# Optimization experiments

Measured on AMD Instinct MI355X. Metric: run time of the kernel, lower is better.

## Reference

```python
import jax, jax.numpy as jnp
from jax import lax
import numpy as np

D_MODEL = 1024
BATCH = 2
SEQ = 8192
DEPTH = 4

BR_WIDTH = 512
N_BRANCH = 3
CONV_WIDTH = 3
HG_HEADS = 4
HG_DK = BR_WIDTH // HG_HEADS
HG_DV = BR_WIDTH // HG_HEADS
HG_CHUNK = 64
F_FLOOR = 1e-30
NSA_QHEADS = 8
NSA_KVHEADS = 2
NSA_GROUP = NSA_QHEADS // NSA_KVHEADS
NSA_HD = BR_WIDTH // NSA_QHEADS
CMP_BLOCK = 32
CMP_STRIDE = 16
CMP_HIDDEN = 256
SLC_BLOCK = 64
SLC_TOPK = 16
WINDOW = 512
Q_BLOCK = 128
ROPE_THETA = 10000.0
D_FF = 2816
N_FFN = 2
N_NORMS = 6
EPS = 1e-6
SEL_FORCE = 1e6
MASK_VALUE = -1e30
KV_COLS = NSA_KVHEADS * NSA_HD
IN_SIZES = (BR_WIDTH,) * 3 + (BR_WIDTH,) * 4 + (BR_WIDTH,) + (KV_COLS,) * 6 + (3 * NSA_QHEADS, N_BRANCH * D_MODEL)
IN_COLS = 3 * BR_WIDTH + 4 * BR_WIDTH + BR_WIDTH + 6 * KV_COLS + 3 * NSA_QHEADS + N_BRANCH * D_MODEL


def rmsnorm(x, g):
    x32 = x.astype(jnp.float32)
    y = x32 * lax.rsqrt(jnp.mean(x32 * x32, axis=-1, keepdims=True) + EPS)
    return (y * g.astype(jnp.float32)).astype(x.dtype)


def rope(x, positions):
    hd = x.shape[-1]
    half = hd // 2
    inv = ROPE_THETA ** (-jnp.arange(half, dtype=jnp.float32) * 2.0 / hd)
    ang = positions.astype(jnp.float32)[..., None] * inv
    cos = jnp.cos(ang)[:, :, None, :]
    sin = jnp.sin(ang)[:, :, None, :]
    x32 = x.astype(jnp.float32)
    x1, x2 = x32[..., :half], x32[..., half:]
    return jnp.concatenate([x1 * cos - x2 * sin, x2 * cos + x1 * sin], axis=-1).astype(x.dtype)


def masked_softmax(s, mask):
    s = jnp.where(mask, s.astype(jnp.float32), MASK_VALUE)
    m = jnp.max(s, axis=-1, keepdims=True)
    e = jnp.where(mask, jnp.exp(s - m), 0.0)
    d = jnp.sum(e, axis=-1, keepdims=True)
    return e / jnp.where(d > 0, d, 1.0)


def swiglu(h, wg, wu, wd):
    return (jax.nn.silu(h @ wg) * (h @ wu)) @ wd


def short_conv_mixer(b, c, xt, w):
    v = c * xt
    y = lax.conv_general_dilated(v, w[:, None, :].astype(v.dtype), window_strides=(1,),
                                 padding=[(CONV_WIDTH - 1, 0)],
                                 dimension_numbers=('NWC', 'WIO', 'NWC'),
                                 feature_group_count=BR_WIDTH)
    return b * y


def hgrn2_mixer(q, f_logit, i, g, lb, gnorm):
    B, S, _ = q.shape
    dt = q.dtype
    f32 = jnp.float32
    q = jax.nn.silu(q.astype(f32))
    z = f_logit.astype(f32)
    f = lb + (1.0 - lb) * jax.nn.sigmoid(z)
    log_f = jnp.log(jnp.maximum(f, F_FLOOR))
    k = (1.0 - lb) * jax.nn.sigmoid(-z)
    v = i.astype(f32)
    n = S // HG_CHUNK

    def chunks(a, d):
        return a.reshape(B, n, HG_CHUNK, HG_HEADS, d).transpose(1, 0, 3, 2, 4)

    tri = jnp.tril(jnp.ones((HG_CHUNK, HG_CHUNK), dtype=bool))[:, :, None]
    tri_f = tri.astype(f32)

    def step(state, xs):
        qc, kc, vc, lc = xs
        bcum = jnp.cumsum(lc, axis=2)
        diff = bcum[:, :, :, None, :] - bcum[:, :, None, :, :]
        decay = jnp.exp(jnp.where(tri, diff, 0.0)) * tri_f
        attn = jnp.einsum('bhtd,bhsd,bhtsd->bhts', qc, kc, decay)
        o = (jnp.einsum('bhts,bhsv->bhtv', attn, vc)
             + jnp.einsum('bhtd,bhdv->bhtv', qc * jnp.exp(bcum), state))
        b_last = bcum[:, :, -1]
        new_state = (jnp.exp(b_last)[..., None] * state
                     + jnp.einsum('bhsd,bhsv->bhdv', kc * jnp.exp(b_last[:, :, None] - bcum), vc))
        return new_state, o

    state0 = jnp.zeros((B, HG_HEADS, HG_DK, HG_DV), f32)
    _, o = lax.scan(step, state0, (chunks(q, HG_DK), chunks(k, HG_DK), chunks(v, HG_DV), chunks(log_f, HG_DK)))
    o = o.transpose(1, 0, 3, 2, 4).reshape(B, S, HG_HEADS, HG_DV)
    o = rmsnorm(o, gnorm) * jax.nn.silu(g.astype(f32).reshape(B, S, HG_HEADS, HG_DV))
    return o.reshape(B, S, BR_WIDTH).astype(dt)


def compress_blocks(k, pe, w1, w2):
    B, S, H, hd = k.shape
    ch = k.reshape(B, S // CMP_STRIDE, CMP_STRIDE, H, hd)
    blk = jnp.concatenate([ch[:, :-1], ch[:, 1:]], axis=2)
    blk = blk + pe[None, None, :, None, :].astype(blk.dtype)
    flat = blk.transpose(0, 1, 3, 2, 4).reshape(B, blk.shape[1], H, CMP_BLOCK * hd)
    return jax.nn.gelu(flat @ w1) @ w2


def nsa_mixer(q, kc, vc, ks, vs, kw, vw, gate_logits, positions, pe, w1, w2):
    B, S, _ = q.shape
    scale = NSA_HD ** -0.5
    q = rope(q.reshape(B, S, NSA_QHEADS, NSA_HD), positions).reshape(B, S, NSA_KVHEADS, NSA_GROUP, NSA_HD)
    kvr = lambda a: a.reshape(B, S, NSA_KVHEADS, NSA_HD)
    kc, ks, kw = rope(kvr(kc), positions), rope(kvr(ks), positions), rope(kvr(kw), positions)
    vc, vs, vw = kvr(vc), kvr(vs), kvr(vw)
    gates = jax.nn.sigmoid(gate_logits.reshape(B, S, NSA_KVHEADS, NSA_GROUP, 3))

    k_cmp = compress_blocks(kc, pe[0], w1[0], w2[0])
    v_cmp = compress_blocks(vc, pe[1], w1[1], w2[1])
    n_cmp = k_cmp.shape[1]
    cmp_start = jnp.arange(n_cmp) * CMP_STRIDE
    cmp_end = cmp_start + CMP_BLOCK - 1
    n_sel = S // SLC_BLOCK
    top_k = min(SLC_TOPK, n_sel)
    sel_start = jnp.arange(n_sel) * SLC_BLOCK
    overlap = ((cmp_start[:, None] < sel_start[None, :] + SLC_BLOCK)
               & (cmp_start[:, None] + CMP_BLOCK > sel_start[None, :])).astype(jnp.float32)
    ks_blk = ks.transpose(0, 2, 1, 3).reshape(B, NSA_KVHEADS, n_sel, SLC_BLOCK, NSA_HD)
    vs_blk = vs.transpose(0, 2, 1, 3).reshape(B, NSA_KVHEADS, n_sel, SLC_BLOCK, NSA_HD)
    gather = jax.vmap(jax.vmap(lambda blk, ix: blk[ix]))
    pad = ((0, 0), (WINDOW, 0), (0, 0), (0, 0))
    kw_pad, vw_pad = jnp.pad(kw, pad), jnp.pad(vw, pad)
    jsel = jnp.arange(n_sel)

    def block(qb_i):
        t0 = qb_i * Q_BLOCK
        qb = lax.dynamic_slice_in_dim(q, t0, Q_BLOCK, axis=1)
        gb = lax.dynamic_slice_in_dim(gates, t0, Q_BLOCK, axis=1)
        t = t0 + jnp.arange(Q_BLOCK)
        s = jnp.einsum('btkgd,bnkd->bkgtn', qb, k_cmp) * scale
        p_cmp = masked_softmax(s, cmp_end[None, :] <= t[:, None])
        o_cmp = jnp.einsum('bkgtn,bnkd->btkgd', p_cmp.astype(v_cmp.dtype), v_cmp)
        imp = jnp.einsum('bkgtn,nj->bktj', p_cmp, overlap)
        cur = t // SLC_BLOCK
        forced = (jsel[None] == 0) | (jsel[None] == cur[:, None]) | (jsel[None] == cur[:, None] - 1)
        score = jnp.where(forced, SEL_FORCE, jnp.where(sel_start[None] <= t[:, None], imp, -SEL_FORCE))
        _, idx = lax.top_k(score, top_k)
        k_sel = gather(ks_blk, idx)
        v_sel = gather(vs_blk, idx).reshape(B, NSA_KVHEADS, Q_BLOCK, top_k * SLC_BLOCK, NSA_HD)
        s = jnp.einsum('btkgd,bktnld->bkgtnl', qb, k_sel) * scale
        pos = idx[..., None] * SLC_BLOCK + jnp.arange(SLC_BLOCK)
        smask = (pos <= t[:, None, None])[:, :, None]
        p = masked_softmax(s.reshape(B, NSA_KVHEADS, NSA_GROUP, Q_BLOCK, top_k * SLC_BLOCK),
                           smask.reshape(B, NSA_KVHEADS, 1, Q_BLOCK, top_k * SLC_BLOCK))
        o_slc = jnp.einsum('bkgtm,bktmd->btkgd', p.astype(v_sel.dtype), v_sel)
        kwb = lax.dynamic_slice_in_dim(kw_pad, t0, Q_BLOCK + WINDOW, axis=1)
        vwb = lax.dynamic_slice_in_dim(vw_pad, t0, Q_BLOCK + WINDOW, axis=1)
        s_pos = t0 - WINDOW + jnp.arange(Q_BLOCK + WINDOW)
        wmask = (s_pos[None] <= t[:, None]) & (s_pos[None] > t[:, None] - WINDOW) & (s_pos[None] >= 0)
        s = jnp.einsum('btkgd,bskd->bkgts', qb, kwb) * scale
        p = masked_softmax(s, wmask)
        o_win = jnp.einsum('bkgts,bskd->btkgd', p.astype(vwb.dtype), vwb)
        o = gb[..., 0:1] * o_cmp + gb[..., 1:2] * o_slc + gb[..., 2:3] * o_win
        return o.reshape(B, Q_BLOCK, NSA_QHEADS * NSA_HD)

    out = lax.map(block, jnp.arange(S // Q_BLOCK))
    return out.transpose(1, 0, 2, 3).reshape(B, S, BR_WIDTH)


def hybrid_mixer(h, positions, w_in, conv_w, lb, gnorm, cmp_pe, cmp_w1, cmp_w2, w_branch, w_out):
    B, S, _ = h.shape
    u = h @ w_in
    split_pts = [int(v) for v in np.cumsum(IN_SIZES)[:-1]]
    (a_b, a_c, a_x, hq, hf, hi, hg, nq, nkc, nvc, nks, nvs, nkw, nvw, ngate, mgate) = jnp.split(u, split_pts, axis=-1)
    y_a = short_conv_mixer(a_b, a_c, a_x, conv_w)
    y_b = hgrn2_mixer(hq, hf, hi, hg, lb, gnorm)
    y_c = nsa_mixer(nq, nkc, nvc, nks, nvs, nkw, nvw, ngate, positions, cmp_pe, cmp_w1, cmp_w2)
    br = jnp.stack([y_a, y_b.astype(y_a.dtype), y_c.astype(y_a.dtype)], axis=2)
    proj = jnp.einsum('bsnw,nwd->bsnd', br, w_branch)
    g = jax.nn.sigmoid(mgate.reshape(B, S, N_BRANCH, D_MODEL))
    return jnp.sum(g * proj, axis=2) @ w_out


def setup_inputs(seed: int = 0) -> dict:
    key = jax.random.key(seed)
    ks = jax.random.split(key, 16)
    nrm = lambda k, shape, sc: jax.random.normal(k, shape, jnp.float32) * sc
    x = nrm(ks[0], (BATCH, SEQ, D_MODEL), 1.0)
    offset = jax.random.randint(ks[1], (BATCH, 1), 0, 1024, dtype=jnp.int32)
    positions = offset + jnp.arange(SEQ, dtype=jnp.int32)[None, :]
    hgrn_lb_logits = nrm(ks[2], (DEPTH, BR_WIDTH), 0.1)
    norm_gains = 1.0 + nrm(ks[3], (DEPTH, N_NORMS, D_MODEL), 0.05)
    w_ffn_gate = nrm(ks[4], (DEPTH, N_FFN, D_MODEL, D_FF), D_MODEL ** -0.5)
    w_ffn_up = nrm(ks[5], (DEPTH, N_FFN, D_MODEL, D_FF), D_MODEL ** -0.5)
    w_ffn_down = nrm(ks[6], (DEPTH, N_FFN, D_FF, D_MODEL), D_FF ** -0.5)
    w_in = nrm(ks[7], (DEPTH, D_MODEL, IN_COLS), D_MODEL ** -0.5)
    conv_w = nrm(ks[8], (DEPTH, CONV_WIDTH, BR_WIDTH), CONV_WIDTH ** -0.5)
    hgrn_gnorm = 1.0 + nrm(ks[9], (DEPTH, HG_DV), 0.05)
    cmp_pe = nrm(ks[10], (DEPTH, 2, CMP_BLOCK, NSA_HD), 0.1)
    cmp_w1 = nrm(ks[11], (DEPTH, 2, CMP_BLOCK * NSA_HD, CMP_HIDDEN), (CMP_BLOCK * NSA_HD) ** -0.5)
    cmp_w2 = nrm(ks[12], (DEPTH, 2, CMP_HIDDEN, NSA_HD), CMP_HIDDEN ** -0.5)
    w_branch = nrm(ks[13], (DEPTH, N_BRANCH, BR_WIDTH, D_MODEL), BR_WIDTH ** -0.5)
    w_out = nrm(ks[14], (DEPTH, D_MODEL, D_MODEL), D_MODEL ** -0.5)
    return {'x': x, 'positions': positions, 'hgrn_lb_logits': hgrn_lb_logits, 'norm_gains': norm_gains,
            'w_ffn_gate': w_ffn_gate, 'w_ffn_up': w_ffn_up, 'w_ffn_down': w_ffn_down, 'w_in': w_in,
            'conv_w': conv_w, 'hgrn_gnorm': hgrn_gnorm, 'cmp_pe': cmp_pe, 'cmp_w1': cmp_w1,
            'cmp_w2': cmp_w2, 'w_branch': w_branch, 'w_out': w_out}


def reference(x, positions, hgrn_lb_logits, norm_gains, w_ffn_gate, w_ffn_up, w_ffn_down, w_in,
# ... rest of the reference not shown
```

## Files before the change

kernel.hip:

```cpp
#include <hip/hip_runtime.h>
#include <hip/hip_cooperative_groups.h>
#include <cstdio>
namespace cg = cooperative_groups;

#define LAS __attribute__((address_space(3)))
typedef unsigned short u16;
typedef unsigned int u32;
typedef __attribute__((ext_vector_type(8))) short bf16x8;
typedef __attribute__((ext_vector_type(4))) short bf16x4;
typedef __attribute__((ext_vector_type(4))) float f32x4;

#define T_TOK 16384
#define SEQL 8192
#define DM 1024
#define DFF 2816
#define EPSN 1e-6f

#define W_GU0 0ul
#define W_D0 11534336ul
#define W_GU1 17301504ul
#define W_D1 28835840ul
#define W_IN 34603008ul
#define W_BR (W_IN + 16777216ul)
#define W_OUT (W_BR + 3145728ul)
// ... 311 lines not shown
          *(uint2*)(H + (size_t)(row0 + r) * DM + i * 256 + lane * 4) = o;
        }
    }
  }
}

__device__ __forceinline__ void phase_rope_table(const Params& p) {
  float2* cs = (float2*)(p.ws + OFF_ROPE);
  const size_t nth = (size_t)VGRID * 256;
  for (size_t e = (size_t)BIDX * 256 + TIDX; e < (size_t)T_TOK * 32; e += nth) {
    const int t = (int)(e >> 5), i = (int)(e & 31);
    const float inv = powf(10000.0f, -(float)i * (2.0f / 64.0f));
    const float ang = (float)p.pos[t] * inv;
    double rev = (double)ang * 0.15915494309189535;
    rev -= floor(rev);
    const float fr = (float)rev;
    cs[e] = make_float2(__builtin_amdgcn_cosf(fr), __builtin_amdgcn_sinf(fr));
  }
}

#define G8REGS_DECL uint4 R_a0, R_a1, R_a2, R_a3, R_b0, R_b1, R_b2, R_b3
#define G8REGS_PARAMS uint4& ra0, uint4& ra1, uint4& ra2, uint4& ra3, uint4& rb0, uint4& rb1, uint4& rb2, uint4& rb3
#define G8REGS_ARGS R_a0, R_a1, R_a2, R_a3, R_b0, R_b1, R_b2, R_b3
template <int MI, int NJ>
__device__ __forceinline__ void gemm8(f32x4 (&acc)[MI][NJ], G8REGS_PARAMS, bool pre, const u16* __restrict__ A, int lda,
                                      const u16* __restrict__ Bt, int ldb, int kbeg, int kend,
                                      int row0, int col0, int nrow0, int ncol0, int nkbeg, u16* smem, int tid) {
  const int lane = tid & 63, wave = tid >> 6;
  const int wm = wave >> 2, wn = wave & 3;
  constexpr int AROWS = 32 * MI;
  constexpr int BROWS = 64 * NJ;
  u16* sA = smem;
  u16* sB = smem + 2 * AROWS * 64;
  const int lrow = tid >> 3, lkc = tid & 7;
  const u16* Ag = A + (size_t)(row0 + lrow) * lda + kbeg + lkc * 8;
  const u16* Bg = Bt + (size_t)(col0 + lrow) * ldb + kbeg + lkc * 8;
  const size_t a64 = (size_t)64 * lda, b64 = (size_t)64 * ldb;
  const int nk = (kend - kbeg) >> 6;
  const long long nAoff = (long long)(nrow0 - row0) * lda + (nkbeg - kbeg);
  const long long nBoff = (long long)(ncol0 - col0) * ldb + (nkbeg - kbeg);
  u16* wa = sA + lrow * 64 + ((lkc ^ (lrow & 7)) * 8);
  u16* wb = sB + lrow * 64 + ((lkc ^ (lrow & 7)) * 8);
#define G8LOADP(ga_, gb_) do { \
    ra0 = *(const uint4*)(ga_); ra1 = *(const uint4*)((ga_) + a64); \
    if (MI == 8) { ra2 = *(const uint4*)((ga_) + 2 * a64); ra3 = *(const uint4*)((ga_) + 3 * a64); } \
    rb0 = *(const uint4*)(gb_); if (NJ >= 2) rb1 = *(const uint4*)((gb_) + b64); \
    if (NJ == 4) { rb2 = *(const uint4*)((gb_) + 2 * b64); rb3 = *(const uint4*)((gb_) + 3 * b64); } } while (0)
#define G8STORE(buf_) do { u16* wa_ = wa + (buf_) * AROWS * 64; u16* wb_ = wb + (buf_) * BROWS * 64; \
    *(uint4*)(wa_) = ra0; *(uint4*)(wa_ + 64 * 64) = ra1; \
    if (MI == 8) { *(uint4*)(wa_ + 128 * 64) = ra2; *(uint4*)(wa_ + 192 * 64) = ra3; } \
    *(uint4*)(wb_) = rb0; if (NJ >= 2) *(uint4*)(wb_ + 64 * 64) = rb1; \
    if (NJ == 4) { *(uint4*)(wb_ + 128 * 64) = rb2; *(uint4*)(wb_ + 192 * 64) = rb3; } } while (0)
  if (!pre) G8LOADP(Ag, Bg);
  G8STORE(0);
  {
    const u16* ga_ = (1 < nk) ? Ag + 64 : Ag + nAoff;
    const u16* gb_ = (1 < nk) ? Bg + 64 : Bg + nBoff;
    G8LOADP(ga_, gb_);
  }
  __syncthreads();
  const int sw0 = ((lane >> 4) ^ (lane & 7)) * 8;
  const int dsw = (sw0 ^ 32) - sw0;
  const u16* ra_ = sA + (wm * (16 * MI) + (lane & 15)) * 64 + sw0;
  const u16* rb_ = sB + (wn * (16 * NJ) + (lane & 15)) * 64 + sw0;
  for (int kt = 0; kt < nk; ++kt) {
    const int buf = kt & 1;
    {
      G8STORE(buf ^ 1);
      const u16* ga_ = (kt + 2 < nk) ? Ag + (kt + 2) * 64 : Ag + nAoff;
      const u16* gb_ = (kt + 2 < nk) ? Bg + (kt + 2) * 64 : Bg + nBoff;
      G8LOADP(ga_, gb_);
    }
    __builtin_amdgcn_sched_barrier(0);
    __builtin_amdgcn_s_setprio(1);
    const u16* a = ra_ + buf * AROWS * 64;
    const u16* b = rb_ + buf * BROWS * 64;
#pragma unroll
    for (int ks = 0; ks < 2; ++ks) {
      const u16* a_ = ks ? a + dsw : a;
      const u16* b_ = ks ? b + dsw : b;
      bf16x8 bfr[NJ];
#pragma unroll
      for (int j = 0; j < NJ; ++j) bfr[j] = *(const bf16x8*)(b_ + j * 16 * 64);
#pragma unroll
      for (int ih = 0; ih < MI / 2; ++ih) {
        bf16x8 af[2];
#pragma unroll
        for (int i = 0; i < 2; ++i) af[i] = *(const bf16x8*)(a_ + (ih * 2 + i) * 16 * 64);
#pragma unroll
        for (int i = 0; i < 2; ++i)
#pragma unroll
          for (int j = 0; j < NJ; ++j) acc[ih * 2 + i][j] = mfma16(af[i], bfr[j], acc[ih * 2 + i][j]);
      }
    }
    __builtin_amdgcn_s_setprio(0);
    __builtin_amdgcn_sched_barrier(0);
    __syncthreads();
  }
#undef G8LOADP
#undef G8STORE
}

#define ZERO_ACC8(acc, NJ_)                             \
  _Pragma("unroll") for (int i_ = 0; i_ < 8; ++i_)      \
  _Pragma("unroll") for (int j_ = 0; j_ < (NJ_); ++j_) { acc[i_][j_] = (f32x4){0.f, 0.f, 0.f, 0.f}; }

__device__ __forceinline__ int real_vb(volatile LAS unsigned* vb_) {
  int b = __builtin_amdgcn_readfirstlane((int)vb_[2]);
  asm volatile("" : "+s"(b));
  return b;
}

__device__ __forceinline__ void phase_ffn_up(const Params& p, const u16* Wgu, u16* smem, volatile LAS unsigned* vb_) {
  const u16* H = (const u16*)(p.ws + OFF_H);
  u16* act = (u16*)(p.ws + OFF_ACT);
  const int tid = RTID;
  const int lane = tid & 63, wave = tid >> 6;
  const int wm = wave >> 2, wn = wave & 3;
  const int vb = real_vb(vb_);
  const int step = gridDim.x >> 3;
  G8REGS_DECL;
  bool pre = false;
  for (int lt = vb >> 3; lt < 8 * 20; lt += step) {
    const int nt = lt >> 3, mt = (vb & 7) * 8 + (lt & 7);
    const int ltn = (lt + step < 8 * 20) ? lt + step : lt;
    f32x4 acc[8][4];
    ZERO_ACC8(acc, 4);
    gemm8<8, 4>(acc, G8REGS_ARGS, pre, H, 1024, Wgu, 1024, 0, 1024, mt * 256, nt * 256,
                ((vb & 7) * 8 + (ltn & 7)) * 256, (ltn >> 3) * 256, 0, smem, tid);
    pre = true;
#pragma unroll
    for (int i = 0; i < 8; ++i)
#pragma unroll
      for (int jp = 0; jp < 2; ++jp) {
#pragma unroll
        for (int r = 0; r < 4; ++r) {
          const float g = acc[i][2 * jp][r], u = acc[i][2 * jp + 1][r];
          smem[(wm * 128 + i * 16 + (lane >> 4) * 4 + r) * 136 + (wn * 2 + jp) * 16 + (lane & 15)] = f2bf(siluf_(g) * u);
        }
        __builtin_amdgcn_sched_barrier(0);
      }
    __syncthreads();
#pragma unroll
    for (int k = 0; k < 8; ++k) {
      const int c = tid + 512 * k;
      const int row = c >> 4, ch = c & 15;
      const uint4 v = *(const uint4*)(smem + row * 136 + ch * 8);
      *(uint4*)(act + (size_t)(mt * 256 + row) * DFF + nt * 128 + ch * 8) = v;
    }
    __syncthreads();
  }
  for (int lt = vb >> 3; lt < 8 * 4; lt += step) {
    const int hn = lt >> 3, mt = (vb & 7) * 8 + (lt & 7);
    f32x4 acc[8][2];
    ZERO_ACC8(acc, 2);
    G8REGS_DECL;
    R_b2 = R_b3 = make_uint4(0u, 0u, 0u, 0u);
    gemm8<8, 2>(acc, G8REGS_ARGS, false, H, 1024, Wgu, 1024, 0, 1024, mt * 256, 5120 + hn * 128, mt * 256, 5120 + hn * 128, 0, smem, tid);
    const int col = (160 + hn * 4 + wn) * 16 + (lane & 15);
#pragma unroll
    for (int i = 0; i < 8; ++i)
#pragma unroll
      for (int r = 0; r < 4; ++r) {
        const int row = mt * 256 + wm * 128 + i * 16 + (lane >> 4) * 4 + r;
        const float g = acc[i][0][r], u = acc[i][1][r];
        act[(size_t)row * DFF + col] = f2bf(siluf_(g) * u);
      }
  }
}

__device__ __forceinline__ void phase_gemm_f32(const u16* A, const u16* Bt, int K, u16* out, u16* smem,
                                               volatile LAS unsigned* vb_) {
  const int tid = RTID;
  const int lane = tid & 63, wave = tid >> 6;
  const int wm = wave >> 2, wn = wave & 3;
  const int vb = real_vb(vb_);
  G8REGS_DECL;
  R_b1 = R_b2 = R_b3 = make_uint4(0u, 0u, 0u, 0u);
  const int step = gridDim.x >> 3;
  bool pre = false;
  for (int lt = vb >> 3; lt < 8 * 4; lt += step) {
    const int nt = lt >> 3, mt = (vb & 7) * 8 + (lt & 7);
    const int ltn = (lt + step < 8 * 4) ? lt + step : lt;
    f32x4 acc[8][4];
    ZERO_ACC8(acc, 4);
    gemm8<8, 4>(acc, G8REGS_ARGS, pre, A, K, Bt, K, 0, K, mt * 256, nt * 256, ((vb & 7) * 8 + (ltn & 7)) * 256, (ltn >> 3) * 256, 0, smem, tid);
    pre = true;
#pragma unroll
    for (int i = 0; i < 8; ++i)
#pragma unroll
      for (int j = 0; j < 4; ++j)
#pragma unroll
        for (int r = 0; r < 4; ++r)
          smem[(wm * 128 + i * 16 + (lane >> 4) * 4 + r) * 264 + wn * 64 + j * 16 + (lane & 15)] = f2bf(acc[i][j][r]);
    __syncthreads();
    const int tid2 = RTID;
#pragma unroll
    for (int k = 0; k < 16; ++k) {
      const int c = tid2 + 512 * k;
      const int row = c >> 5, ch = c & 31;
      const uint4 v = *(const uint4*)(smem + row * 264 + ch * 8);
      *(uint4*)(out + (size_t)(mt * 256 + row) * 1024 + nt * 256 + ch * 8) = v;
    }
    __syncthreads();
  }
}

__device__ __forceinline__ void phase_win(const Params& p, int part, u16* smem, volatile LAS unsigned* vb_) {
  const u16* H = (const u16*)(p.ws + OFF_H);
  const u16* W = (const u16*)(p.ws + W_IN);
  const int tid = RTID;
  const int lane = tid & 63, wave = tid >> 6;
  const int wm = wave >> 2, wn = wave & 3;
  const int NT = part ? 20 : 12;
  const int vb = real_vb(vb_);
  G8REGS_DECL;
  R_b1 = R_b2 = R_b3 = make_uint4(0u, 0u, 0u, 0u);
  const int step = gridDim.x >> 3;
  bool pre = false;
  auto ntile = [&](int nl_) { return (part == 0) ? ((nl_ < 6) ? nl_ : (14 + nl_ - 6)) : ((nl_ < 8) ? (6 + nl_) : (20 + nl_ - 8)); };
  for (int lt = vb >> 3; lt < 8 * NT; lt += step) {
    const int nl = lt >> 3, mt = (vb & 7) * 8 + (lt & 7);
    const int nt = ntile(nl);
    const int ltn = (lt + step < 8 * NT) ? lt + step : lt;
    const int nmt = (vb & 7) * 8 + (ltn & 7), nnt = ntile(ltn >> 3);
    u16* dstA; u16* dstB; int ldA, ldB;
    {
      const int ct = nt * 2;
      if (ct < 12) { dstA = (u16*)(p.ws + OFF_UCONV) + ct * 128; ldA = 1536; }
      else if (ct < 28) { dstA = (u16*)(p.ws + OFF_UHG) + (ct - 12) * 128; ldA = 2048; }
      else if (ct < 40) { dstA = (u16*)(p.ws + OFF_UNSA) + (ct - 28) * 128; ldA = 1536; }
      else { dstA = (u16*)(p.ws + OFF_UMG) + (ct - 40) * 128; ldA = 3072; }
      dstB = dstA + 128; ldB = ldA;
    }
    f32x4 acc[8][4];
    ZERO_ACC8(acc, 4);
    gemm8<8, 4>(acc, G8REGS_ARGS, pre, H, 1024, W, 1024, 0, 1024, mt * 256, nt * 256, nmt * 256, nnt * 256, 0, smem, tid);
    pre = true;
#pragma unroll
    for (int i = 0; i < 8; ++i)
#pragma unroll
// ... 22 lines not shown
  const int wm = wave >> 2, wn = wave & 3;
  const int vb = real_vb(vb_);
  for (int it = vb; it < 64; it += gridDim.x) {
    const int m = it >> 5, mt = (it >> 1) & 15, nt = it & 1;
    const u16* A = (const u16*)(p.ws + OFF_CMPA) + (size_t)m * 2048 * 2048;
    const u16* Bt = (const u16*)(p.ws + W_C1) + (size_t)m * 256 * 2048;
    u16* Hc = (u16*)(p.ws + OFF_HC) + (size_t)m * 2048 * 256;
    f32x4 acc[4][2];
#pragma unroll
    for (int i = 0; i < 4; ++i)
#pragma unroll
      for (int j = 0; j < 2; ++j) acc[i][j] = (f32x4){0.f, 0.f, 0.f, 0.f};
    {
      G8REGS_DECL;
      R_a2 = R_a3 = R_b2 = R_b3 = make_uint4(0u, 0u, 0u, 0u);
      gemm8<4, 2>(acc, G8REGS_ARGS, false, A, 2048, Bt, 2048, 0, 2048, mt * 128, nt * 128, mt * 128, nt * 128, 0, smem, tid);
    }
#pragma unroll
    for (int i = 0; i < 4; ++i)
#pragma unroll
      for (int j = 0; j < 2; ++j) {
        const int col = nt * 128 + wn * 32 + j * 16 + (lane & 15);
#pragma unroll
        for (int r = 0; r < 4; ++r) {
          const int row = mt * 128 + wm * 64 + i * 16 + (lane >> 4) * 4 + r;
          const float x = acc[i][j][r];
          const float u = 0.7978845608028654f * (x + 0.044715f * x * x * x);
          Hc[(size_t)row * 256 + col] = f2bf(x * sigmoidf_(2.0f * u));
        }
      }
  }
}

__device__ __forceinline__ void phase_cmp2(const Params& p, int l, u16* smem) {
  (void)l;
  u16* kcmp = (u16*)(p.ws + OFF_KCMP);
  u16* vcmpT = (u16*)(p.ws + OFF_VCMP);
  const int tid = TIDX;
  const int lane = tid & 63, wave = tid >> 6;
  const int wm = wave >> 1, wn = wave & 1;
  for (int it = BIDX; it < 32; it += VGRID) {
    const int m = it >> 4, mt = it & 15;
    const u16* A = (const u16*)(p.ws + OFF_HC) + (size_t)m * 2048 * 256;
    const u16* Bt = (const u16*)(p.ws + W_C2) + (size_t)m * 64 * 256;
    f32x4 acc[4][2];
#pragma unroll
    for (int i = 0; i < 4; ++i)
#pragma unroll
      for (int j = 0; j < 2; ++j) acc[i][j] = (f32x4){0.f, 0.f, 0.f, 0.f};
    gemm_acc<2>(acc, A, 256, Bt, 256, 0, 256, mt * 128, 0, smem);
#pragma unroll
    for (int i = 0; i < 4; ++i)
#pragma unroll
      for (int j = 0; j < 2; ++j) {
        const int d = wn * 32 + j * 16 + (lane & 15);
#pragma unroll
        for (int r = 0; r < 4; ++r) {
          const int row = mt * 128 + wm * 64 + i * 16 + (lane >> 4) * 4 + r;
          if (row < 2044) {
            const int b = row / 1022, r2 = row % 1022;
            const int n = r2 >> 1, kh = r2 & 1;
            if (m == 0) kcmp[((size_t)(b * 2 + kh) * 8 + (n >> 6)) * 4096 + kfrag_off(n & 63, d)] = f2bf(acc[i][j][r]);
            else vcmpT[((size_t)(b * 2 + kh) * 8 + (n >> 6)) * 4096 + vfrag_off(d, n & 63)] = f2bf(acc[i][j][r]);
          } else {
            const int bk = row - 2044;
            if (m == 0) kcmp[((size_t)bk * 8 + 7) * 4096 + kfrag_off(63, d)] = 0;
            else vcmpT[((size_t)bk * 8 + 7) * 4096 + vfrag_off(d, 63)] = 0;
          }
        }
      }
  }
}

__device__ __forceinline__ void phase_merge(const Params& p, u16* smem, volatile LAS unsigned* vb_) {
  const u16* Y = (const u16*)(p.ws + OFF_Y);
  const u16* W = (const u16*)(p.ws + W_BR);
  const u16* MG = (const u16*)(p.ws + OFF_UMG);
  u16* outp = (u16*)(p.ws + OFF_H);
  const int tid = RTID;
  const int lane = tid & 63, wave = tid >> 6;
  const int wm = wave >> 2, wn = wave & 3;
  const int vb = real_vb(vb_);
  const int step = gridDim.x >> 3;
  for (int lt = vb >> 3; lt < 16 * 4; lt += step) {
    const int nt = lt >> 4, mt = (vb & 7) * 16 + (lt & 15);
    f32x4 tot[4][4];
    ZERO_ACC(tot);
    for (int n = 0; n < 3; ++n) {
      f32x4 acc[4][4];
      ZERO_ACC(acc);
      {
        G8REGS_DECL;
        R_a2 = R_a3 = make_uint4(0u, 0u, 0u, 0u);
        gemm8<4, 4>(acc, G8REGS_ARGS, false, Y, 1536, W, 1536, n * 512, n * 512 + 512, mt * 128, nt * 256,
                    mt * 128, nt * 256, n * 512, smem, tid);
      }
      const int tid2 = RTID;
#pragma unroll
      for (int k = 0; k < 8; ++k) {
        const int c = tid2 + 512 * k;
        const int row = c >> 5, ch = c & 31;
        *(uint4*)(smem + row * 264 + ch * 8) = *(const uint4*)(MG + (size_t)(mt * 128 + row) * 3072 + n * 1024 + nt * 256 + ch * 8);
      }
      __syncthreads();
#pragma unroll
      for (int i = 0; i < 4; ++i)
#pragma unroll
        for (int j = 0; j < 4; ++j)
#pragma unroll
          for (int r = 0; r < 4; ++r) {
            const float g = sigmoidf_(bf2f(smem[(wm * 64 + i * 16 + (lane >> 4) * 4 + r) * 264 + wn * 64 + j * 16 + (lane & 15)]));
            tot[i][j][r] += g * acc[i][j][r];
            if (r == 3) __builtin_amdgcn_sched_barrier(0);
          }
      __syncthreads();
    }
#pragma unroll
    for (int i = 0; i < 4; ++i)
#pragma unroll
      for (int j = 0; j < 4; ++j)
#pragma unroll
        for (int r = 0; r < 4; ++r)
          smem[(wm * 64 + i * 16 + (lane >> 4) * 4 + r) * 264 + wn * 64 + j * 16 + (lane & 15)] = f2bf(tot[i][j][r]);
    __syncthreads();
    const int tid3 = RTID;
#pragma unroll
    for (int k = 0; k < 8; ++k) {
      const int c = tid3 + 512 * k;
      const int row = c >> 5, ch = c & 31;
      *(uint4*)(outp + (size_t)(mt * 128 + row) * 1024 + nt * 256 + ch * 8) = *(const uint4*)(smem + row * 264 + ch * 8);
    }
    __syncthreads();
  }
}

__device__ __forceinline__ void unpack8(const uint4& v, float (&f)[8]) {
  f[0] = __uint_as_float(v.x << 16); f[1] = __uint_as_float(v.x & 0xffff0000u);
  f[2] = __uint_as_float(v.y << 16); f[3] = __uint_as_float(v.y & 0xffff0000u);
  f[4] = __uint_as_float(v.z << 16); f[5] = __uint_as_float(v.z & 0xffff0000u);
  f[6] = __uint_as_float(v.w << 16); f[7] = __uint_as_float(v.w & 0xffff0000u);
}
__device__ __forceinline__ uint4 pack8(const float (&f)[8]) {
  return make_uint4(pack2bf(f[0], f[1]), pack2bf(f[2], f[3]), pack2bf(f[4], f[5]), pack2bf(f[6], f[7]));
}
__device__ __forceinline__ void load8f(const float* p, float (&f)[8]) {
  const float4 a = *(const float4*)(p), b = *(const float4*)(p + 4);
  f[0] = a.x; f[1] = a.y; f[2] = a.z; f[3] = a.w; f[4] = b.x; f[5] = b.y; f[6] = b.z; f[7] = b.w;
}

__device__ __forceinline__ void phase_prep(const Params& p, int l) {
  const u16* Uc = (const u16*)(p.ws + OFF_UCONV);
  const u16* Un = (const u16*)(p.ws + OFF_UNSA);
  u16* Y = (u16*)(p.ws + OFF_Y);
  u16* qr = (u16*)(p.ws + OFF_QR);
  u16* KR = (u16*)(p.ws + OFF_KR);
  u16* VT = (u16*)(p.ws + OFF_VT);
  u16* CA = (u16*)(p.ws + OFF_CMPA);
  float* gates = (float*)(p.ws + OFF_GATES);
  const float* cs = (const float*)(p.ws + OFF_ROPE);
  const int tid = TIDX;
  const size_t nth = (size_t)VGRID * 256;
  const size_t gt = (size_t)BIDX * 256 + tid;
  for (size_t e = gt; e < (size_t)T_TOK * 64; e += nth) {
    const int t = (int)(e >> 6), c0 = (int)(e & 63) * 8;
    const int s = t & (SEQL - 1);
    float w0[8], w1[8], w2[8], bb[8], cv[8], xv[8], acc[8];
    load8f(p.convw + (l * 3 + 0) * 512 + c0, w0);
    load8f(p.convw + (l * 3 + 1) * 512 + c0, w1);
    load8f(p.convw + (l * 3 + 2) * 512 + c0, w2);
    const u16* r2 = Uc + (size_t)t * 1536 + c0;
    unpack8(*(const uint4*)(r2), bb);
    unpack8(*(const uint4*)(r2 + 512), cv);
    unpack8(*(const uint4*)(r2 + 1024), xv);
#pragma unroll
    for (int j = 0; j < 8; ++j) acc[j] = w2[j] * (cv[j] * xv[j]);
    if (s >= 1) {
      unpack8(*(const uint4*)(r2 - 1536 + 512), cv);
      unpack8(*(const uint4*)(r2 - 1536 + 1024), xv);
#pragma unroll
// ... 91 lines not shown
#pragma unroll
      for (int e = 0; e < 8; ++e) {
        u32 h[4];
#pragma unroll
        for (int j = 0; j < 4; ++j) {
          const u32 word = (e < 2) ? w[j].x : (e < 4) ? w[j].y : (e < 6) ? w[j].z : w[j].w;
          h[j] = (e & 1) ? (word >> 16) : (word & 0xffffu);
        }
        uint2 o;
        o.x = h[0] | (h[1] << 16);
        o.y = h[2] | (h[3] << 16);
        *(uint2*)(vd + vfrag_off(d0 + e, key0)) = o;
      }
    }
    for (int idx = tid; idx < 384; idx += 256) {
      const int i = idx / 24, gI = idx % 24;
      gates[(size_t)(t0 + i) * 24 + gI] = sigmoidf_(bf2f(Un[(size_t)(t0 + i) * 1536 + 1280 + gI]));
    }
  }
}

typedef unsigned long long u64;

__device__ __forceinline__ int kfrag_off(int key, int d) {
  return (((key >> 4) * 2 + (d >> 5)) * 64 + ((d >> 3) & 3) * 16 + (key & 15)) * 8 + (d & 7);
}
__device__ __forceinline__ int vfrag_off(int d, int key) {
  return (((d >> 4) * 2 + (key >> 5)) * 64 + ((key >> 2) & 3) * 16 + (d & 15)) * 8 + ((key >> 4) & 1) * 4 + (key & 3);
}
__device__ __forceinline__ void k_load64(bf16x8 (&kq)[8], const u16* __restrict__ Kp, int lane) {
  const u16* kr = Kp + lane * 8;
#pragma unroll
  for (int i = 0; i < 8; ++i) kq[i] = *(const bf16x8*)(kr + i * 512);
}
__device__ __forceinline__ void v_load64(bf16x8 (&vq)[8], const u16* __restrict__ Vp, int lane) {
  const u16* vr = Vp + lane * 8;
#pragma unroll
  for (int i = 0; i < 8; ++i) vq[i] = *(const bf16x8*)(vr + i * 512);
}
template <class MaskF>
__device__ __forceinline__ void qk64(const bf16x8 (&kq)[8], const bf16x8 (&qf)[2], float scale, MaskF maskf, int lane,
                                     f32x4 (&st)[4]) {
  const int q = lane >> 4;
#pragma unroll
  for (int kt = 0; kt < 4; ++kt) {
    f32x4 z = {0.f, 0.f, 0.f, 0.f};
    z = mfma16(kq[2 * kt], qf[0], z);
    z = mfma16(kq[2 * kt + 1], qf[1], z);
#pragma unroll
    for (int r = 0; r < 4; ++r) st[kt][r] = maskf(kt * 16 + q * 4 + r) ? z[r] * scale : -INFINITY;
  }
}
__device__ __forceinline__ void qk64_lim(const bf16x8 (&kq)[8], const bf16x8 (&qf)[2], float scale, int lim2,
                                         f32x4 (&st)[4]) {
#pragma unroll
  for (int kt = 0; kt < 4; ++kt) {
    f32x4 z = {0.f, 0.f, 0.f, 0.f};
    z = mfma16(kq[2 * kt], qf[0], z);
    z = mfma16(kq[2 * kt + 1], qf[1], z);
#pragma unroll
    for (int r = 0; r < 4; ++r) st[kt][r] = ((kt * 16 + r) <= lim2) ? z[r] * scale : -INFINITY;
  }
}
__device__ __forceinline__ void pv64(const bf16x8 (&vq)[8], const f32x4 (&pr)[4], f32x4 (&o)[4]) {
#pragma unroll
  for (int hf = 0; hf < 2; ++hf) {
    uint4 pw;
    pw.x = pack2bf(pr[2 * hf][0], pr[2 * hf][1]); pw.y = pack2bf(pr[2 * hf][2], pr[2 * hf][3]);
    pw.z = pack2bf(pr[2 * hf + 1][0], pr[2 * hf + 1][1]); pw.w = pack2bf(pr[2 * hf + 1][2], pr[2 * hf + 1][3]);
    const bf16x8 pb = __builtin_bit_cast(bf16x8, pw);
#pragma unroll
    for (int dt = 0; dt < 4; ++dt) o[dt] = mfma16(vq[dt * 2 + hf], pb, o[dt]);
  }
}
#define EXP2F(x) __builtin_amdgcn_exp2f(x)
__device__ __forceinline__ void softmax_update(f32x4 (&st)[4], float& m, float& lsum, f32x4 (&o)[4]) {
  float mx = -1e30f;
#pragma unroll
  for (int kt = 0; kt < 4; ++kt)
#pragma unroll
    for (int r = 0; r < 4; ++r) mx = fmaxf(mx, st[kt][r]);
  mx = fmaxf(mx, __shfl_xor(mx, 16));
  mx = fmaxf(mx, __shfl_xor(mx, 32));
  const float mnew = fmaxf(m, mx);
  const float alpha = EXP2F(m - mnew);
  float ps = 0.f;
#pragma unroll
  for (int kt = 0; kt < 4; ++kt)
#pragma unroll
    for (int r = 0; r < 4; ++r) {
      const float pv = EXP2F(st[kt][r] - mnew);
      st[kt][r] = pv;
      ps += pv;
    }
  lsum = lsum * alpha + ps;
  m = mnew;
  if (__builtin_amdgcn_ballot_w64(alpha != 1.0f)) {
#pragma unroll
    for (int dt = 0; dt < 4; ++dt) o[dt] *= alpha;
  }
}

#define SB0 __builtin_amdgcn_sched_barrier(0)

__device__ __forceinline__ void phase_nsa_attn(const Params& p, char* smem, volatile LAS unsigned* vb_) {
  const u16* qr = (const u16*)(p.ws + OFF_QR);
  const u16* kcmp = (const u16*)(p.ws + OFF_KCMP);
  const u16* vcmpT = (const u16*)(p.ws + OFF_VCMP);
  const u16* KS = (const u16*)(p.ws + OFF_KR) + (size_t)1 * 2097152;
  const u16* KW = (const u16*)(p.ws + OFF_KR) + (size_t)2 * 2097152;
  const u16* VS = (const u16*)(p.ws + OFF_VT);
  const u16* VW = (const u16*)(p.ws + OFF_VT) + (size_t)2097152;
  const float* gates = (const float*)(p.ws + OFF_GATES);
  u16* Y = (u16*)(p.ws + OFF_Y);
  const int tid = TIDX;
  const int lane = tid & 63, wave = tid >> 6;
  const int c16 = lane & 15, q = lane >> 4;
  const int tq = c16 >> 2, g = c16 & 3;
  const float scale = 0.125f * 1.4426950408889634f;
  float* impl = (float*)smem + wave * 512;
  const int rvb_ = real_vb(vb_);
  int bid_ = (((rvb_ >> 3) * 2 + HALF_) << 3) | (rvb_ & 7);
  asm volatile("" : "+s"(bid_));
  const int xcd_ = bid_ & 7;
  for (int li = bid_ >> 3; li < 256; li += (VGRID >> 3)) {
    const int b = xcd_ >> 2, kh = (xcd_ >> 1) & 1, grp = li * 2 + (xcd_ & 1);
    const int s0 = (grp * 4 + wave) * 4;
    const int s = s0 + tq;
    const int t = b * SEQL + s;
    const int head = kh * 4 + g;
    bf16x8 qf[2];
    qf[0] = *(const bf16x8*)(qr + (size_t)t * 512 + head * 64 + q * 8);
    qf[1] = *(const bf16x8*)(qr + (size_t)t * 512 + head * 64 + 32 + q * 8);
    const float gt0 = gates[(size_t)t * 24 + kh * 12 + g * 3 + 0];
    const float gt1 = gates[(size_t)t * 24 + kh * 12 + g * 3 + 1];
    const float gt2 = gates[(size_t)t * 24 + kh * 12 + g * 3 + 2];
    const size_t kvb = (size_t)(b * 2 + kh);
    float* yl = (float*)smem + 2048 + wave * 1024 + lane;
    bf16x8 kA[8];
    bf16x8 vA[8];

    {
      const int nvalid = (s >= 31) ? (((s - 31) >> 4) + 1) : 0;
      const int slast = s0 + 3;
      const int nvmax = (slast >= 31) ? (((slast - 31) >> 4) + 1) : 0;
      const int ntile = (nvmax + 63) >> 6;
      const u16* Kb = kcmp + kvb * 512 * 64;
      const u16* Vb = vcmpT + kvb * 64 * 512;
      if (ntile > 0) {
        float m = -1e30f, lsum = 0.f;
        k_load64(kA, Kb, lane);
        for (int i = 0; i < ntile; ++i) {
          const int n0 = i * 64;
          const int nn = (i + 1 < ntile ? i + 1 : i) * 64;
          f32x4 st[4];
          qk64_lim(kA, qf, scale, nvalid - 1 - n0 - q * 4, st);
          SB0;
          k_load64(kA, Kb + (size_t)nn * 64, lane);
          SB0;
          float mx = -1e30f;
#pragma unroll
          for (int kt = 0; kt < 4; ++kt)
#pragma unroll
            for (int r = 0; r < 4; ++r) mx = fmaxf(mx, st[kt][r]);
          mx = fmaxf(mx, __shfl_xor(mx, 16));
          mx = fmaxf(mx, __shfl_xor(mx, 32));
          const float mnew = fmaxf(m, mx);
          float ps = 0.f;
#pragma unroll
          for (int kt = 0; kt < 4; ++kt)
#pragma unroll
            for (int r = 0; r < 4; ++r) ps += EXP2F(st[kt][r] - mnew);
          lsum = lsum * EXP2F(m - mnew) + ps;
          m = mnew;
        }
        lsum += __shfl_xor(lsum, 16);
        lsum += __shfl_xor(lsum, 32);
        const float invl = (lsum > 0.f) ? 1.0f / lsum : 0.f;
        f32x4 o[4];
#pragma unroll
        for (int dt = 0; dt < 4; ++dt) o[dt] = (f32x4){0.f, 0.f, 0.f, 0.f};
        float carry = 0.f;
      SB0;
// ... 504 lines not shown
#pragma unroll
        for (unsigned j = 0; j < 16; ++j) { const unsigned c = xb_ld(&bar[XB_XCNT(j)]); sum += c; cnt += (c > 0u) ? 1u : 0u; mine = (j == x) ? c : mine; }
        if (sum == G) break;
        __builtin_amdgcn_s_sleep(1);
        if ((++sp & 255u) == 0u) { if (xb_ld(&bar[XB_TMO])) break; if (sp > XB_SPIN_CAP) { atomicAdd(&bar[XB_TMO], 1u); break; } }
    }
    nloc = mine > 0u ? mine : 1u; nx = cnt > 0u ? cnt : 1u;
}
__device__ __forceinline__ void xcd_barrier(const XcdBarrier& b) {
    asm volatile("s_waitcnt vmcnt(0)" ::: "memory");
    __syncthreads();
    if (threadIdx.x == 0) {
        unsigned* bar = b.bar;
        __builtin_amdgcn_s_waitcnt(0);
        unsigned nloc = b.st[0], nx = b.st[1];
        if (nloc == 0u) { xcd_barrier_complete(bar, b.x, nloc, nx); b.st[0] = nloc; b.st[1] = nx; }
        const unsigned old = xb_add(&bar[XB_XSUB(b.x)], 1u);
        const unsigned gen = old / nloc;
        if (old + 1u == (gen + 1u) * nloc) {
            __builtin_amdgcn_fence(__ATOMIC_RELEASE, "agent");
            asm volatile("s_waitcnt vmcnt(0)" ::: "memory");
            const unsigned og = xb_add(&bar[XB_TOP], 1u);
            const unsigned tg = og / nx;
            if (og + 1u == (tg + 1u) * nx) xb_add(&bar[XB_TOPGEN], 1u);
            else XB_SPIN(xb_ld(&bar[XB_TOPGEN]) == tg, bar);
            __builtin_amdgcn_fence(__ATOMIC_ACQUIRE, "agent");
            xb_add(&bar[XB_XGEN(b.x)], 1u);
            asm volatile("s_waitcnt vmcnt(0)" ::: "memory");
        } else {
            XB_SPIN(xb_ld(&bar[XB_XGEN(b.x)]) == gen, bar);
            __builtin_amdgcn_fence(__ATOMIC_ACQUIRE, "agent");
            asm volatile("s_waitcnt vmcnt(0)" ::: "memory");
        }
    }
    __syncthreads();
}

#define SMEM_HALF 71680
#define SMEM_BYTES 143360
#ifndef XREP
#define XREP 0
#endif
#ifndef REPMASK
#define REPMASK 0
#endif
#define NREP(st) (((st) >= 0 && (st) != 2 && (st) != 7 && (st) != 11 && (st) != 14 && ((REPMASK >> (st)) & 1)) ? 2 : 1)
__global__ void __launch_bounds__(512, 2) mega(Params p) {
  cg::grid_group grid = cg::this_grid();
  __shared__ __attribute__((aligned(16))) char smem[SMEM_BYTES];
  __shared__ uint4 xb_words;
  u16* sm16 = (u16*)smem;
  char* smh = smem + (int)HALF_ * SMEM_HALF;
  char* ws = p.ws;
  if (threadIdx.x == 0) xb_words = make_uint4(0u, 0u, 0u, 0u);
  __syncthreads();
  XcdBarrier xb = xcd_barrier_post((unsigned*)(ws + OFF_BAR), (volatile LAS unsigned*)&xb_words);
  if (threadIdx.x == 0) ((volatile LAS unsigned*)&xb_words)[2] = blockIdx.x;
  for (int gs = -1; gs < 60; ++gs) {
    const int l = (gs < 0) ? 0 : gs / 15;
    const int st = (gs < 0) ? -1 : gs % 15;
    const float* g = p.gains + (size_t)l * 6 * 1024;
    for (int rep_ = 0; rep_ < NREP(st); ++rep_) {
    if (st == 0 || st == 12) {
      phase_ffn_up(p, (const u16*)(ws + (st == 0 ? W_GU0 : W_GU1)), sm16, xb.st);
    } else if (st == 1 || st == 10 || st == 13) {
      const u16* A = (const u16*)(ws + (st == 10 ? OFF_H : OFF_ACT));
      const u16* Bt = (const u16*)(ws + (st == 10 ? W_OUT : (st == 1 ? W_D0 : W_D1)));
      const int K = (st == 10) ? 1024 : DFF;
      u16* outp = (u16*)(ws + (st == 10 ? OFF_D2 : OFF_D));
      phase_gemm_f32(A, Bt, K, outp, sm16, xb.st);
    } else if (st == -1 || st == 2 || st == 11 || st == 14) {
      if (st == -1) phase_rope_table(p);
      const int mode = (st == -1) ? 0 : 1;
      const u16* D = (const u16*)(ws + (st == 11 ? OFF_D2 : OFF_D));
      const float* gD = g + (st == 2 ? 1 : (st == 11 ? 3 : 5)) * 1024;
      const float scale = (st == 11) ? 1.0f : 0.5f;
      const float* gH = (st == -1) ? g : g + (st == 2 ? 2 : (st == 11 ? 4 : 6)) * 1024;
      const bool writeH = !(st == 14 && l == 3);
      phase_norm(p, mode, D, gD, scale, gH, writeH);
      if (XREP == 3) phase_norm(p, 2, D, gD, scale, gH, writeH);
      if (XREP == 4 && (st == -1 || (st == 14 && l < 3))) phase_convert(p, (st == -1) ? 0 : l + 1, (float*)smh);
      if (st == -1 || (st == 14 && l < 3)) phase_convert(p, (st == -1) ? 0 : l + 1, (float*)smh);
    } else if (st == 3 || st == 5) {
      phase_win(p, st == 5 ? 1 : 0, sm16, xb.st);
      if (st == 5) phase_cmp1(p, sm16, xb.st);
    } else if (st == 4) {
      phase_prep(p, l);
    } else if (st == 6) {
      phase_cmp2(p, l, (u16*)smh);
      phase_hg_local(p, l, smh);
    } else if (st == 7) {
      for (int r2_ = 0; r2_ < (XREP == 1 ? 2 : 1); ++r2_) phase_nsa_attn(p, smh, xb.st);
      phase_hg_scan(p);
    } else if (st == 8) {
      phase_hg_out(p, l, smh);
    } else if (st == 9) {
      phase_merge(p, sm16, xb.st);
    }
    }
    if (gs < 0) {
      grid.sync();
      if (threadIdx.x == 0) {
        unsigned* bar = (unsigned*)(ws + OFF_BAR);
        unsigned npop = 0, lower = 0, mine = 0; bool uni = true; unsigned first = 0;
        unsigned myx = xb.x;
        asm volatile("" : "+s"(myx));
#pragma unroll 1
        for (unsigned j = 0; j < 16; ++j) {
          const unsigned c = xb_ld(&bar[XB_XCNT(j)]);
          if (c > 0u) { if (npop == 0u) first = c; else if (c != first) uni = false; ++npop; if (j < myx) ++lower; }
          if (j == myx) mine = c;
        }
        const unsigned rank = ((volatile LAS unsigned*)&xb_words)[3];
        unsigned v = blockIdx.x;
        if (uni && npop == 8u && mine * 8u == gridDim.x && rank < mine) v = rank * 8u + lower;
        ((volatile LAS unsigned*)&xb_words)[2] = v;
      }
      __syncthreads();
    }
    else if (gs < 59) xcd_barrier(xb);
    if (XREP == 2 && gs < 59) xcd_barrier(xb);
  }
}

extern "C" void kernel_launch(void* const* d_in, const int* in_sizes, int n_in,
                              void* d_out, int out_size, void* d_ws, size_t ws_size,
                              hipStream_t stream) {
  static int grid_blocks = 0;
  if (!grid_blocks) {
    int dev = 0, cus = 0, per_cu = 0;
    hipGetDevice(&dev);
    hipDeviceGetAttribute(&cus, hipDeviceAttributeMultiprocessorCount, dev);
    hipOccupancyMaxActiveBlocksPerMultiprocessor(&per_cu, mega, 512, 0);
    if (per_cu > 1) per_cu = 1;
    if (per_cu < 1) per_cu = 1;
    grid_blocks = cus * per_cu;
  }
  if (ws_size < (size_t)WS_NEEDED) {
    fprintf(stderr, "workspace too small: %zu < %zu\n", ws_size, (size_t)WS_NEEDED);
    return;
  }
  Params p{};
  p.x_in = (const float*)d_in[0];
  p.pos = (const int*)d_in[1];
  p.lb_logits = (const float*)d_in[2];
  p.gains = (const float*)d_in[3];
  p.wg = (const float*)d_in[4];
  p.wu = (const float*)d_in[5];
  p.wd = (const float*)d_in[6];
  p.win = (const float*)d_in[7];
  p.convw = (const float*)d_in[8];
  p.gnorm = (const float*)d_in[9];
  p.pe = (const float*)d_in[10];
  p.cw1 = (const float*)d_in[11];
  p.cw2 = (const float*)d_in[12];
  p.wbr = (const float*)d_in[13];
  p.wout = (const float*)d_in[14];
  p.x = (float*)d_out;
  p.ws = (char*)d_ws;
  hipMemsetAsync((char*)d_ws + OFF_BAR, 0, 16384, stream);
  void* args[] = {&p};
  hipError_t e = hipLaunchCooperativeKernel((void*)mega, dim3(grid_blocks), dim3(512), args, 0, stream);
  if (e != hipSuccess) fprintf(stderr, "coop launch failed: %s (grid %d)\n", hipGetErrorString(e), grid_blocks);
}
```

Baseline: 7.734 ms.

## Prefetch across GEMM tiles, lazy softmax rescale, hoist A-fragment loads

Several changes land together. The FFN-up loop now prefetches the first tail tile on its last full tile, and the merge phase keeps prefetch registers across its three branch GEMMs and into the next tile, so global loads overlap compute. The GEMM inner loop loads all A fragments before issuing the MFMAs. The online softmax now rescales only when the running max grows by more than a threshold, which skips most exp and multiply work. phase_cmp1 is moved ahead of phase_win. These trade higher register pressure and some overflow margin in the deferred rescale for less load latency and less arithmetic.

```diff
diff --git a/kernel.hip b/kernel.hip
--- a/kernel.hip
+++ b/kernel.hip
@@ -417,15 +417,14 @@
       bf16x8 bfr[NJ];
 #pragma unroll
       for (int j = 0; j < NJ; ++j) bfr[j] = *(const bf16x8*)(b_ + j * 16 * 64);
-#pragma unroll
-      for (int ih = 0; ih < MI / 2; ++ih) {
-        bf16x8 af[2];
-#pragma unroll
-        for (int i = 0; i < 2; ++i) af[i] = *(const bf16x8*)(a_ + (ih * 2 + i) * 16 * 64);
-#pragma unroll
-        for (int i = 0; i < 2; ++i)
-#pragma unroll
-          for (int j = 0; j < NJ; ++j) acc[ih * 2 + i][j] = mfma16(af[i], bfr[j], acc[ih * 2 + i][j]);
+      {
+        bf16x8 af[MI];
+#pragma unroll
+        for (int i = 0; i < MI; ++i) af[i] = *(const bf16x8*)(a_ + i * 16 * 64);
+#pragma unroll
+        for (int i = 0; i < MI; ++i)
+#pragma unroll
+          for (int j = 0; j < NJ; ++j) acc[i][j] = mfma16(af[i], bfr[j], acc[i][j]);
       }
     }
     __builtin_amdgcn_s_setprio(0);
@@ -458,11 +457,13 @@
   bool pre = false;
   for (int lt = vb >> 3; lt < 8 * 20; lt += step) {
     const int nt = lt >> 3, mt = (vb & 7) * 8 + (lt & 7);
-    const int ltn = (lt + step < 8 * 20) ? lt + step : lt;
+    const bool last_full = (lt + step >= 8 * 20);
+    const int ltn = last_full ? (vb >> 3) : lt + step;
+    const int nrow = ((vb & 7) * 8 + (ltn & 7)) * 256;
+    const int ncol = last_full ? 5120 + (ltn >> 3) * 128 : (ltn >> 3) * 256;
     f32x4 acc[8][4];
     ZERO_ACC8(acc, 4);
-    gemm8<8, 4>(acc, G8REGS_ARGS, pre, H, 1024, Wgu, 1024, 0, 1024, mt * 256, nt * 256,
-                ((vb & 7) * 8 + (ltn & 7)) * 256, (ltn >> 3) * 256, 0, smem, tid);
+    gemm8<8, 4>(acc, G8REGS_ARGS, pre, H, 1024, Wgu, 1024, 0, 1024, mt * 256, nt * 256, nrow, ncol, 0, smem, tid);
     pre = true;
 #pragma unroll
     for (int i = 0; i < 8; ++i)
@@ -489,9 +490,7 @@
     const int hn = lt >> 3, mt = (vb & 7) * 8 + (lt & 7);
     f32x4 acc[8][2];
     ZERO_ACC8(acc, 2);
-    G8REGS_DECL;
-    R_b2 = R_b3 = make_uint4(0u, 0u, 0u, 0u);
-    gemm8<8, 2>(acc, G8REGS_ARGS, false, H, 1024, Wgu, 1024, 0, 1024, mt * 256, 5120 + hn * 128, mt * 256, 5120 + hn * 128, 0, smem, tid);
+    gemm8<8, 2>(acc, G8REGS_ARGS, pre && (gridDim.x == 256), H, 1024, Wgu, 1024, 0, 1024, mt * 256, 5120 + hn * 128, mt * 256, 5120 + hn * 128, 0, smem, tid);
     const int col = (160 + hn * 4 + wn) * 16 + (lane & 15);
 #pragma unroll
     for (int i = 0; i < 8; ++i)
@@ -680,19 +679,21 @@
   const int wm = wave >> 2, wn = wave & 3;
   const int vb = real_vb(vb_);
   const int step = gridDim.x >> 3;
+  G8REGS_DECL;
+  R_a2 = R_a3 = make_uint4(0u, 0u, 0u, 0u);
+  bool pre = false;
   for (int lt = vb >> 3; lt < 16 * 4; lt += step) {
     const int nt = lt >> 4, mt = (vb & 7) * 16 + (lt & 15);
+    const int ltn = (lt + step < 16 * 4) ? lt + step : lt;
+    const int nmt = (vb & 7) * 16 + (ltn & 15), nnt = ltn >> 4;
     f32x4 tot[4][4];
     ZERO_ACC(tot);
     for (int n = 0; n < 3; ++n) {
       f32x4 acc[4][4];
       ZERO_ACC(acc);
-      {
-        G8REGS_DECL;
-        R_a2 = R_a3 = make_uint4(0u, 0u, 0u, 0u);
-        gemm8<4, 4>(acc, G8REGS_ARGS, false, Y, 1536, W, 1536, n * 512, n * 512 + 512, mt * 128, nt * 256,
-                    mt * 128, nt * 256, n * 512, smem, tid);
-      }
+      gemm8<4, 4>(acc, G8REGS_ARGS, pre, Y, 1536, W, 1536, n * 512, n * 512 + 512, mt * 128, nt * 256,
+                  (n < 2) ? mt * 128 : nmt * 128, (n < 2) ? nt * 256 : nnt * 256, (n < 2) ? (n + 1) * 512 : 0, smem, tid);
+      pre = true;
       const int tid2 = RTID;
 #pragma unroll
       for (int k = 0; k < 8; ++k) {
@@ -950,23 +951,24 @@
     for (int r = 0; r < 4; ++r) mx = fmaxf(mx, st[kt][r]);
   mx = fmaxf(mx, __shfl_xor(mx, 16));
   mx = fmaxf(mx, __shfl_xor(mx, 32));
-  const float mnew = fmaxf(m, mx);
-  const float alpha = EXP2F(m - mnew);
+  float mnew = fmaxf(m, mx);
+  if (__builtin_amdgcn_ballot_w64(mnew - m > 6.0f)) {
+    const float alpha = EXP2F(m - mnew);
+    lsum *= alpha;
+    m = mnew;
+#pragma unroll
+    for (int dt = 0; dt < 4; ++dt) o[dt] *= alpha;
+  }
   float ps = 0.f;
 #pragma unroll
   for (int kt = 0; kt < 4; ++kt)
 #pragma unroll
     for (int r = 0; r < 4; ++r) {
-      const float pv = EXP2F(st[kt][r] - mnew);
+      const float pv = EXP2F(st[kt][r] - m);
       st[kt][r] = pv;
       ps += pv;
     }
-  lsum = lsum * alpha + ps;
-  m = mnew;
-  if (__builtin_amdgcn_ballot_w64(alpha != 1.0f)) {
-#pragma unroll
-    for (int dt = 0; dt < 4; ++dt) o[dt] *= alpha;
-  }
+  lsum += ps;
 }
 
 #define SB0 __builtin_amdgcn_sched_barrier(0)
@@ -1637,8 +1639,8 @@
       if (XREP == 4 && (st == -1 || (st == 14 && l < 3))) phase_convert(p, (st == -1) ? 0 : l + 1, (float*)smh);
       if (st == -1 || (st == 14 && l < 3)) phase_convert(p, (st == -1) ? 0 : l + 1, (float*)smh);
     } else if (st == 3 || st == 5) {
+      if (st == 5) phase_cmp1(p, sm16, xb.st);
       phase_win(p, st == 5 ? 1 : 0, sm16, xb.st);
-      if (st == 5) phase_cmp1(p, sm16, xb.st);
     } else if (st == 4) {
       phase_prep(p, l);
     } else if (st == 6) {
```

Measured after the change: 7.637 ms. About the same (-1.2%).
